# Kernel optimization log

Hardware: AMD Instinct MI355X
Metric: run time of the kernel (lower is better)

## Reference

```python
"""One inference step of a hybrid diffusion / flow-matching backbone (DEPTH layers).

Each layer runs two parallel token mixers on one adaLN-modulated RMS-normalised input:
  A) FNet Fourier mixing over 4 channel groups (real part of the orthonormal DFT over positions x group
     channels; latent positions are the 2-D grid rows x GRID_W columns), then a linear map;
  B) bidirectional Mamba-2 SSD with grouped B/C heads, centred depthwise conv on x/B/C, chunked scans
     (one per direction, separate dt / A parameters, summed), SiLU(z) gate and gated RMSNorm,
     then a branch projection.
The branches are merged with per-channel sigmoid gates and one output projection, followed by an
adaLN-modulated squared-ReLU MLP. Residuals are gated by the adaLN gates. One final RMSNorm.

Context tokens are an un-noised prefix: same weights, modulated by c_ctx, reading only context.
Latent SSD scans start from the cached final context scan state of the same direction.

Inputs:
  x_prompt        (BATCH, SEQ, D_MODEL)            context tokens of new requests
  x_sample        (DEC_BATCH, DEC_SEQ, D_MODEL)    noisy latent tokens (grid DEC_SEQ//GRID_W x GRID_W)
  state_ssm_fwd   (DEC_BATCH, DEPTH, N_HEADS, HEAD_DIM, D_STATE)  cached final forward context scan state
  state_ssm_bwd   (DEC_BATCH, DEPTH, N_HEADS, HEAD_DIM, D_STATE)  cached final backward context scan state
  c               (DEC_BATCH, D_MODEL)             conditioning vector of the latent requests
  c_ctx           (D_MODEL,)                       learned context modulation vector
  weights (stacked with leading DEPTH axis)
Output tuple:
  (y_prompt      (BATCH, SEQ, D_MODEL),
   y_sample      (DEC_BATCH, DEC_SEQ, D_MODEL),
   new_state_fwd (BATCH, DEPTH, N_HEADS, HEAD_DIM, D_STATE),
   new_state_bwd (BATCH, DEPTH, N_HEADS, HEAD_DIM, D_STATE))
"""
import jax, jax.numpy as jnp
from jax import lax
import numpy as np

D_MODEL = 1024
BATCH = 32
SEQ = 256
DEPTH = 1
DEC_BATCH = 2
DEC_SEQ = 2048

GRID_W = 64
F_GROUPS = 4
F_GROUP_W = D_MODEL // 4
F_WIDTH = F_GROUPS * F_GROUP_W
D_INNER = 2 * D_MODEL
HEAD_DIM = 64
N_HEADS = D_INNER // HEAD_DIM
N_BC_GROUPS = 4
HEADS_PER_GROUP = N_HEADS // N_BC_GROUPS
D_STATE = 128
CONV_W = 5
CHUNK = 128
D_FF = 4 * D_MODEL
N_BRANCH = 2
N_MOD = 6
D_XBC = D_INNER + 2 * N_BC_GROUPS * D_STATE
D_IN_PROJ = F_WIDTH + D_INNER + D_XBC + 2 * N_HEADS + N_BRANCH * D_MODEL
SPLITS = (F_WIDTH, F_WIDTH + D_INNER, F_WIDTH + D_INNER + D_XBC,
          F_WIDTH + D_INNER + D_XBC + 2 * N_HEADS)
EPS = 1e-6


def rmsnorm(x, g):
    xf = x.astype(jnp.float32)
    y = xf * lax.rsqrt(jnp.mean(xf * xf, axis=-1, keepdims=True) + EPS)
    return (y * g.astype(jnp.float32)).astype(x.dtype)


def dwconv_centred(u, w, b):
    y = lax.conv_general_dilated(
        u, w[:, None, :].astype(u.dtype), window_strides=(1,),
        padding=[(CONV_W // 2, CONV_W // 2)],
        dimension_numbers=('NWC', 'WIO', 'NWC'), feature_group_count=u.shape[-1])
    return y + b.astype(u.dtype)


def fourier_mix(u, grid):
    b, l, _ = u.shape
    uf = u.astype(jnp.float32).reshape(b, l, F_GROUPS, F_GROUP_W)
    if grid:
        rows = l // GRID_W
        uf = uf.reshape(b, rows, GRID_W, F_GROUPS, F_GROUP_W)
        y = jnp.fft.fftn(uf, axes=(1, 2, 4), norm="ortho").real
    else:
        y = jnp.fft.fftn(uf, axes=(1, 3), norm="ortho").real
    return y.reshape(b, l, F_WIDTH).astype(u.dtype)


def ssd_scan(xh, dt, A, Bm, Cm, h0):
    """Chunked Mamba-2 SSD. xh (b,l,H,P), dt (b,l,H), A (H,), Bm/Cm (b,l,G,N), h0 (b,H,P,N); float32."""
    b, l = xh.shape[:2]
    nc = l // CHUNK
    G, R = N_BC_GROUPS, HEADS_PER_GROUP
    x = xh.reshape(b, nc, CHUNK, G, R, HEAD_DIM)
    dtc = dt.reshape(b, nc, CHUNK, G, R)
    acum = jnp.cumsum(dtc * A.reshape(G, R), axis=2)
    xdt = x * dtc[..., None]
    Bc = Bm.reshape(b, nc, CHUNK, G, D_STATE)
    Cc = Cm.reshape(b, nc, CHUNK, G, D_STATE)
    seg = acum[:, :, :, None] - acum[:, :, None, :]
    lower = jnp.tril(jnp.ones((CHUNK, CHUNK), dtype=bool))[:, :, None, None]
    Lmat = jnp.exp(jnp.where(lower, seg, -jnp.inf))
    cb = jnp.einsum('bcign,bcjgn->bcijg', Cc, Bc)
    y_diag = jnp.einsum('bcijg,bcijgr,bcjgrp->bcigrp', cb, Lmat, xdt)
    decay = jnp.exp(acum[:, :, -1:] - acum)
    states = jnp.einsum('bcjgn,bcjgr,bcjgrp->bcgrpn', Bc, decay, xdt)
    chunk_decay = jnp.exp(acum[:, :, -1])

    def step(h, inp):
        s, dcy = inp
        return h * dcy[..., None, None] + s, h

    h0g = h0.reshape(b, G, R, HEAD_DIM, D_STATE)
    h_fin, h_enter = lax.scan(step, h0g, (jnp.moveaxis(states, 1, 0), jnp.moveaxis(chunk_decay, 1, 0)))
    h_enter = jnp.moveaxis(h_enter, 0, 1)
    y_off = jnp.einsum('bcign,bcgrpn,bcigr->bcigrp', Cc, h_enter, jnp.exp(acum))
    y = (y_diag + y_off).reshape(b, l, N_HEADS, HEAD_DIM)
    return y, h_fin.reshape(b, N_HEADS, HEAD_DIM, D_STATE)


def ssd_mixer(z, xbc, dt_raw, h_f0, h_b0, conv_w, conv_b, dt_bias, A_log, D_skip, norm_g):
    f32 = jnp.float32
    b, l, _ = xbc.shape
    xbc = jax.nn.silu(dwconv_centred(xbc, conv_w, conv_b))
    xs, Bm, Cm = jnp.split(xbc, [D_INNER, D_INNER + N_BC_GROUPS * D_STATE], axis=-1)
    xh = xs.astype(f32).reshape(b, l, N_HEADS, HEAD_DIM)
    Bm = Bm.astype(f32).reshape(b, l, N_BC_GROUPS, D_STATE)
    Cm = Cm.astype(f32).reshape(b, l, N_BC_GROUPS, D_STATE)
    dt = jax.nn.softplus(dt_raw.astype(f32).reshape(b, l, 2, N_HEADS) + dt_bias.astype(f32))
    A = -jnp.exp(A_log.astype(f32))
    y_f, h_f = ssd_scan(xh, dt[:, :, 0], A[0], Bm, Cm, h_f0.astype(f32))
    flip = lambda t: jnp.flip(t, axis=1)
    y_b, h_b = ssd_scan(flip(xh), flip(dt[:, :, 1]), A[1], flip(Bm), flip(Cm), h_b0.astype(f32))
    y = y_f + flip(y_b) + xh * D_skip.astype(f32)[:, None]
    y = y.reshape(b, l, D_INNER) * jax.nn.silu(z.astype(f32))
    return rmsnorm(y, norm_g).astype(z.dtype), h_f, h_b


def layer(x, mod, h_f0, h_b0, grid, norm1_g, w_in, w_fourier, conv_w, conv_b, dt_bias, A_log,
          D_skip, ssd_norm_g, w_ssd_out, w_out, norm2_g, w_ff1, w_ff2):
    shift1, scale1, gate1, shift2, scale2, gate2 = [mod[:, k][:, None] for k in range(N_MOD)]
    h = rmsnorm(x, norm1_g) * (1 + scale1) + shift1
    proj = h @ w_in
    u_f, z, xbc, dt_raw, gates = jnp.split(proj, list(SPLITS), axis=-1)
    y_f = fourier_mix(u_f, grid) @ w_fourier
    y_s, h_f, h_b = ssd_mixer(z, xbc, dt_raw, h_f0, h_b0, conv_w, conv_b, dt_bias, A_log,
                              D_skip, ssd_norm_g)
    y_s = y_s @ w_ssd_out
    g_f, g_s = jnp.split(jax.nn.sigmoid(gates), N_BRANCH, axis=-1)
    x = x + gate1 * ((g_f * y_f + g_s * y_s) @ w_out)
    h2 = rmsnorm(x, norm2_g) * (1 + scale2) + shift2
    x = x + gate2 * (jnp.square(jax.nn.relu(h2 @ w_ff1)) @ w_ff2)
    return x, h_f, h_b


def setup_inputs(seed: int = 0) -> dict:
    key = jax.random.key(seed)
    ks = jax.random.split(key, 32)
    f32 = jnp.float32
    nrm = lambda k, shape, s: jax.random.normal(k, shape, f32) * s
    dt0 = jnp.exp(jax.random.uniform(ks[10], (DEPTH, 2, N_HEADS), f32, np.log(1e-3), np.log(1e-1)))
    return {
        "x_prompt": nrm(ks[0], (BATCH, SEQ, D_MODEL), 1.0),
        "x_sample": nrm(ks[1], (DEC_BATCH, DEC_SEQ, D_MODEL), 1.0),
        "state_ssm_fwd": nrm(ks[2], (DEC_BATCH, DEPTH, N_HEADS, HEAD_DIM, D_STATE), 0.1),
        "state_ssm_bwd": nrm(ks[3], (DEC_BATCH, DEPTH, N_HEADS, HEAD_DIM, D_STATE), 0.1),
        "c": nrm(ks[4], (DEC_BATCH, D_MODEL), 1.0),
        "c_ctx": nrm(ks[5], (D_MODEL,), 1.0),
        "w_mod": nrm(ks[6], (DEPTH, D_MODEL, N_MOD * D_MODEL), D_MODEL ** -0.5),
        "b_mod": nrm(ks[7], (DEPTH, N_MOD * D_MODEL), 0.02),
        "norm1_g": 1.0 + nrm(ks[8], (DEPTH, D_MODEL), 0.02),
        "w_in": nrm(ks[9], (DEPTH, D_MODEL, D_IN_PROJ), D_MODEL ** -0.5),
        "w_fourier": nrm(ks[11], (DEPTH, F_WIDTH, D_MODEL), F_WIDTH ** -0.5),
        "conv_w": nrm(ks[12], (DEPTH, CONV_W, D_XBC), CONV_W ** -0.5),
        "conv_b": nrm(ks[13], (DEPTH, D_XBC), 0.02),
        "dt_bias": dt0 + jnp.log(-jnp.expm1(-dt0)),
        "A_log": jnp.log(jax.random.uniform(ks[14], (DEPTH, 2, N_HEADS), f32, 1.0, 16.0)),
        "D_skip": 1.0 + nrm(ks[15], (DEPTH, N_HEADS), 0.1),
        "ssd_norm_g": 1.0 + nrm(ks[16], (DEPTH, D_INNER), 0.02),
        "w_ssd_out": nrm(ks[17], (DEPTH, D_INNER, D_MODEL), D_INNER ** -0.5),
        "w_out": nrm(ks[18], (DEPTH, D_MODEL, D_MODEL), D_MODEL ** -0.5),
        "norm2_g": 1.0 + nrm(ks[19], (DEPTH, D_MODEL), 0.02),
        "w_ff1": nrm(ks[20], (DEPTH, D_MODEL, D_FF), D_MODEL ** -0.5),
        "w_ff2": nrm(ks[21], (DEPTH, D_FF, D_MODEL), D_FF ** -0.5),
        "final_norm_g": 1.0 + nrm(ks[22], (D_MODEL,), 0.02),
    }


def reference(x_prompt, x_sample, state_ssm_fwd, state_ssm_bwd, c, c_ctx, w_mod, b_mod, norm1_g,
              w_in, w_fourier, conv_w, conv_b, dt_bias, A_log, D_skip, ssd_norm_g, w_ssd_out,
              w_out, norm2_g, w_ff1, w_ff2, final_norm_g):
    bp = x_prompt.shape[0]
    xp, xs = x_prompt, x_sample
    zeros = jnp.zeros((bp, N_HEADS, HEAD_DIM, D_STATE), jnp.float32)
    new_f, new_b = [], []
    for i in range(DEPTH):
        mod_ctx = (jax.nn.silu(c_ctx)[None] @ w_mod[i] + b_mod[i]).reshape(1, N_MOD, D_MODEL)
        mod_lat = (jax.nn.silu(c) @ w_mod[i] + b_mod[i]).reshape(c.shape[0], N_MOD, D_MODEL)
        lw = (norm1_g[i], w_in[i], w_fourier[i], conv_w[i], conv_b[i], dt_bias[i], A_log[i],
              D_skip[i], ssd_norm_g[i], w_ssd_out[i], w_out[i], norm2_g[i], w_ff1[i], w_ff2[i])
        xp, hf, hb = layer(xp, mod_ctx, zeros, zeros, False, *lw)
        new_f.append(hf.astype(x_prompt.dtype))
        new_b.append(hb.astype(x_prompt.dtype))
        xs, _, _ = layer(xs, mod_lat, state_ssm_fwd[:, i], state_ssm_bwd[:, i], True, *lw)
    y_prompt = rmsnorm(xp, final_norm_g)
    y_sample = rmsnorm(xs, final_norm_g)
    new_state_fwd = jnp.stack(new_f, axis=1)
    new_state_bwd = jnp.stack(new_b, axis=1)
    return (y_prompt, y_sample, new_state_fwd, new_state_bwd)
```

## Files before the change

kernel.hip:

```cpp
#include <hip/hip_runtime.h>
#include <hip/hip_cooperative_groups.h>
#include <cstdio>
#include <cstdint>
namespace cg = cooperative_groups;

#ifndef PHMASK
#define PHMASK 0xFFFF
#endif
#define PH_ON(n) ((PHMASK >> (n)) & 1)
#ifndef REPEAT_PH
#define REPEAT_PH -1
#endif
#ifndef ONE_LAUNCH
#define ONE_LAUNCH 1
#endif

typedef unsigned short bf16_t;
typedef short bf16x8 __attribute__((ext_vector_type(8)));
typedef float f32x16 __attribute__((ext_vector_type(16)));

#define NT 512
constexpr int T = 12288, TP = 8192;
constexpr int NPH = 13;
constexpr size_t MiB = 1048576;
// ... 18 lines not shown
constexpr int LDS_ST = 147456;
constexpr int LDS_BYTES = 147472;

struct Params {
    const float* in[23];
    float* out;
    unsigned char* ws;
    int ph_lo, ph_hi;
};

__device__ __forceinline__ int tid_opaque() { int t = (int)__builtin_amdgcn_workitem_id_x(); asm volatile("" : "+v"(t)); return t; }
typedef __bf16 bf16x2v __attribute__((ext_vector_type(2)));
typedef float f32x2v __attribute__((ext_vector_type(2)));
__device__ __forceinline__ unsigned pk2(float lo, float hi) { f32x2v v = {lo, hi}; bf16x2v b = __builtin_convertvector(v, bf16x2v); return __builtin_bit_cast(unsigned, b); }
__device__ __forceinline__ bf16_t f2bf(float f) { return (bf16_t)(pk2(f, f) & 0xffffu); }
__device__ __forceinline__ float bf2f(bf16_t h) { return __uint_as_float(((unsigned)h) << 16); }
__device__ __forceinline__ float sigmf(float v) { return __builtin_amdgcn_rcpf(1.f + __expf(-v)); }
__device__ __forceinline__ float siluf(float v) { return v * sigmf(v); }
__device__ __forceinline__ int rowmap(int reg, int lane) { return (reg & 3) + 8 * (reg >> 2) + 4 * (lane >> 5); }


#define XB_TMO      128
#define XB_XCNT(j)  (256  + 64 * (j))
#define XB_XSUB(j)  (1280 + 64 * (j))
#define XB_XGEN(j)  (2304 + 64 * (j))
#define XB_TOP      3328
#define XB_TOPGEN   3392
#define XCD_BAR_WORDS 3456
#define XB_SPIN_CAP (1u << 18)
#define LAS __attribute__((address_space(3)))
__device__ __forceinline__ unsigned xb_ld(unsigned* p)              { return __hip_atomic_load(p, __ATOMIC_RELAXED, __HIP_MEMORY_SCOPE_AGENT); }
__device__ __forceinline__ unsigned xb_add(unsigned* p, unsigned v) { return __hip_atomic_fetch_add(p, v, __ATOMIC_RELAXED, __HIP_MEMORY_SCOPE_AGENT); }
__device__ __forceinline__ unsigned xb_xcc_id() { return (unsigned)__builtin_amdgcn_s_getreg((3 << 11) | 20) & 0xFu; }
#define XB_SPIN(cond, bar) do { unsigned _sp = 0; while (cond) { __builtin_amdgcn_s_sleep(1); \
    if ((++_sp & 255u) == 0u) { if (xb_ld(&(bar)[XB_TMO])) break; if (_sp > XB_SPIN_CAP) { atomicAdd(&(bar)[XB_TMO], 1u); break; } } } } while (0)
struct XcdBarrier { unsigned* bar; unsigned x; volatile LAS unsigned* st; };
__device__ __forceinline__ XcdBarrier xcd_barrier_post(unsigned* bar, volatile LAS unsigned* st) {
    XcdBarrier b; b.bar = bar; b.x = xb_xcc_id(); b.st = st;
    if (__builtin_amdgcn_workitem_id_x() == 0) (void)xb_add(&bar[XB_XCNT(b.x)], 1u);
    return b;
}
__device__ __forceinline__ void xcd_barrier_complete(unsigned* bar, unsigned x, unsigned& nloc, unsigned& nx) {
    const unsigned G = gridDim.x * gridDim.y * gridDim.z;
    unsigned sum, cnt, mine, sp = 0u;
    for (;;) {
        sum = 0u; cnt = 0u; mine = 0u;
#pragma unroll
        for (unsigned j = 0; j < 16; ++j) { const unsigned c = xb_ld(&bar[XB_XCNT(j)]); sum += c; cnt += (c > 0u) ? 1u : 0u; mine = (j == x) ? c : mine; }
        if (sum == G) break;
        __builtin_amdgcn_s_sleep(1);
        if ((++sp & 255u) == 0u) { if (xb_ld(&bar[XB_TMO])) break; if (sp > XB_SPIN_CAP) { atomicAdd(&bar[XB_TMO], 1u); break; } }
    }
    nloc = mine > 0u ? mine : 1u; nx = cnt > 0u ? cnt : 1u;
}
__device__ __forceinline__ void xcd_barrier(const XcdBarrier& b) {
    asm volatile("s_waitcnt vmcnt(0)" ::: "memory");
    __syncthreads();
    if (__builtin_amdgcn_workitem_id_x() == 0) {
        unsigned* bar = b.bar;
        __builtin_amdgcn_s_waitcnt(0);
        unsigned nloc = b.st[0], nx = b.st[1];
        if (nloc == 0u) { xcd_barrier_complete(bar, b.x, nloc, nx); b.st[0] = nloc; b.st[1] = nx; }
        const unsigned old = xb_add(&bar[XB_XSUB(b.x)], 1u);
        const unsigned gen = old / nloc;
        if (old + 1u == (gen + 1u) * nloc) {
            __builtin_amdgcn_fence(__ATOMIC_RELEASE, "agent");
            asm volatile("s_waitcnt vmcnt(0)" ::: "memory");
            const unsigned og = xb_add(&bar[XB_TOP], 1u);
            const unsigned tg = og / nx;
            if (og + 1u == (tg + 1u) * nx) xb_add(&bar[XB_TOPGEN], 1u);
            else XB_SPIN(xb_ld(&bar[XB_TOPGEN]) == tg, bar);
            __builtin_amdgcn_fence(__ATOMIC_ACQUIRE, "agent");
            xb_add(&bar[XB_XGEN(b.x)], 1u);
            asm volatile("s_waitcnt vmcnt(0)" ::: "memory");
        } else {
            XB_SPIN(xb_ld(&bar[XB_XGEN(b.x)]) == gen, bar);
            __builtin_amdgcn_fence(__ATOMIC_ACQUIRE, "agent");
            asm volatile("s_waitcnt vmcnt(0)" ::: "memory");
        }
    }
    __syncthreads();
}

template <int MI, int BK = 64, int NI = 2, int WR = 4>
__device__ __forceinline__ void gemm_mainloop(f32x16 (&acc)[MI][NI], const bf16_t* __restrict__ A, int lda, const bf16_t* __restrict__ Bt, int ldb, int K, unsigned char* lds) {
    constexpr int WC = 8 / WR;
    constexpr int BM = 32 * MI * WR, BN = 32 * NI * WC;
    constexpr int RS = (BK + 8) * 2;
    constexpr int VPR = BK / 8;
    constexpr int RPP = NT / VPR;
    constexpr int NA = BM / RPP, NB = BN / RPP;
    constexpr int ABYTES = BM * RS, BBYTES = BN * RS, STAGE = ABYTES + BBYTES;
    static_assert(NA >= 2 && NA <= 4 && NB >= 2 && NB <= 4 && BM % RPP == 0 && BN % RPP == 0, "tile config");
    const int tid = tid_opaque(), lane = tid & 63, wid = tid >> 6, wr = wid / WC, wc = wid % WC;
    const int lr = tid / VPR, lk = tid % VPR;
    uint4 ra0, ra1, ra2, ra3, rb0, rb1, rb2, rb3;
    const bf16_t* Ap = A + (size_t)lr * lda + lk * 8;
    const bf16_t* Bp = Bt + (size_t)lr * ldb + lk * 8;
    const int nk = K / BK;
    const int wo = lr * RS + lk * 16;
#define G_LOAD(k0) { ra0 = *(const uint4*)(Ap + (k0)); ra1 = *(const uint4*)(Ap + (size_t)RPP * lda + (k0)); \
        if (NA >= 3) ra2 = *(const uint4*)(Ap + (size_t)(2 * RPP) * lda + (k0)); \
        if (NA >= 4) ra3 = *(const uint4*)(Ap + (size_t)(3 * RPP) * lda + (k0)); \
        rb0 = *(const uint4*)(Bp + (k0)); rb1 = *(const uint4*)(Bp + (size_t)RPP * ldb + (k0)); \
        if (NB >= 3) rb2 = *(const uint4*)(Bp + (size_t)(2 * RPP) * ldb + (k0)); \
        if (NB >= 4) rb3 = *(const uint4*)(Bp + (size_t)(3 * RPP) * ldb + (k0)); }
#define S_STORE(buf) { *(uint4*)((buf) + wo) = ra0; *(uint4*)((buf) + wo + RPP * RS) = ra1; \
        if (NA >= 3) *(uint4*)((buf) + wo + 2 * RPP * RS) = ra2; \
        if (NA >= 4) *(uint4*)((buf) + wo + 3 * RPP * RS) = ra3; \
        *(uint4*)((buf) + ABYTES + wo) = rb0; *(uint4*)((buf) + ABYTES + wo + RPP * RS) = rb1; \
        if (NB >= 3) *(uint4*)((buf) + ABYTES + wo + 2 * RPP * RS) = rb2; \
        if (NB >= 4) *(uint4*)((buf) + ABYTES + wo + 3 * RPP * RS) = rb3; }
    ra2 = ra3 = rb2 = rb3 = make_uint4(0, 0, 0, 0);
    __syncthreads();
    G_LOAD(0)
    S_STORE(lds)
    __syncthreads();
    const int aoff = (wr * 32 * MI + (lane & 31)) * RS + (lane >> 5) * 16;
    const int boff = ABYTES + (wc * 32 * NI + (lane & 31)) * RS + (lane >> 5) * 16;
#pragma unroll 1
    for (int kt = 0; kt < nk; ++kt) {
        unsigned char* cur = lds + (kt & 1) * STAGE;
        unsigned char* nxt = lds + ((kt + 1) & 1) * STAGE;
        const bool more = (kt + 1 < nk);
        if (more) { const int k0 = (kt + 1) * BK; G_LOAD(k0) }
#pragma unroll
        for (int ks = 0; ks < BK / 16; ++ks) {
            bf16x8 af[MI], bfr[NI];
#pragma unroll
            for (int mi = 0; mi < MI; ++mi) af[mi] = *(const bf16x8*)(cur + aoff + mi * 32 * RS + ks * 32);
#pragma unroll
            for (int ni = 0; ni < NI; ++ni) bfr[ni] = *(const bf16x8*)(cur + boff + ni * 32 * RS + ks * 32);
#pragma unroll
            for (int mi = 0; mi < MI; ++mi)
#pragma unroll
                for (int ni = 0; ni < NI; ++ni) acc[mi][ni] = __builtin_amdgcn_mfma_f32_32x32x16_bf16(af[mi], bfr[ni], acc[mi][ni], 0, 0, 0);
        }
        if (more) S_STORE(nxt)
        __syncthreads();
    }
#undef G_LOAD
#undef S_STORE
}

template <int MI, int NI = 2>
__device__ __forceinline__ void zero_acc(f32x16 (&acc)[MI][NI]) {
#pragma unroll
    for (int mi = 0; mi < MI; ++mi)
#pragma unroll
        for (int ni = 0; ni < NI; ++ni)
#pragma unroll
            for (int r = 0; r < 16; ++r) acc[mi][ni][r] = 0.f;
}

template <int MI, int NI = 2, int WR = 4, class F>
__device__ __forceinline__ void for_each_acc(f32x16 (&acc)[MI][NI], int row0, int col0, F f) {
    constexpr int WC = 8 / WR;
    const int lane = tid_opaque() & 63, wid = tid_opaque() >> 6, wr = wid / WC, wc = wid % WC;
#pragma unroll
    for (int mi = 0; mi < MI; ++mi)
#pragma unroll
        for (int ni = 0; ni < NI; ++ni) {
            const int col = col0 + wc * 32 * NI + ni * 32 + (lane & 31);
            const int rb = row0 + wr * 32 * MI + mi * 32 + 4 * (lane >> 5);
#pragma unroll
            for (int r = 0; r < 16; ++r) { float v = acc[mi][ni][r]; f(rb + (r & 3) + 8 * (r >> 2), col, v); acc[mi][ni][r] = v; }
        }
}

template <class F>
__device__ __forceinline__ void for_tiles(int n_mt, int n_nt, F f) {
    const int G = gridDim.x, b = blockIdx.x;
    const bool ok = ((G & 7) == 0) && ((n_mt & 7) == 0);
    const int xcd = ok ? (b & 7) : 0, mul = ok ? 8 : 1, mpx = ok ? (n_mt >> 3) : n_mt;
    const int t0 = ok ? (b >> 3) : b, tstep = ok ? (G >> 3) : G, ntot = mpx * n_nt;
#pragma unroll 1
    for (int t = t0; t < ntot; t += tstep) f(xcd + mul * (t % mpx), t / mpx);
}

__device__ __forceinline__ const float* xrow(const Params& p, int t) { return t < TP ? p.in[0] + (size_t)t * 1024 : p.in[1] + (size_t)(t - TP) * 1024; }
__device__ __forceinline__ int modidx(int t) { return t < TP ? 0 : 1 + ((t - TP) >> 11); }

__device__ __forceinline__ void phase_prep(const Params& p, unsigned char* lds) {
    const int tid = tid_opaque();
    float* mod = (float*)(p.ws + WS_MOD);
    constexpr int N_GEMV = 96, N_TR = 5136, N_ZERO = 1, N_TAB = 32 + 32 + 2048;
    constexpr int NITEMS = N_GEMV + N_TR + N_ZERO + N_TAB;
    for (int item = blockIdx.x; item < NITEMS; item += gridDim.x) {
        if (item < N_GEMV) {
            float* sv = (float*)lds;
            float* part = sv + 3072;
            __syncthreads();
            for (int i = tid; i < 3072; i += NT) { const int r = i >> 10, k = i & 1023; const float v = (r == 0) ? p.in[5][k] : p.in[4][(r - 1) * 1024 + k]; sv[i] = siluf(v); }
            __syncthreads();
            const int col = tid & 63, kq = tid >> 6, col0 = item * 64;
            const float* w = p.in[6] + (size_t)(kq * 128) * 6144 + col0 + col;
            float a0 = 0.f, a1 = 0.f, a2 = 0.f;
#pragma unroll 8
            for (int k = 0; k < 128; ++k) { const float wv = w[(size_t)k * 6144]; const int kk = kq * 128 + k; a0 += sv[kk] * wv; a1 += sv[1024 + kk] * wv; a2 += sv[2048 + kk] * wv; }
            part[(kq * 3 + 0) * 64 + col] = a0; part[(kq * 3 + 1) * 64 + col] = a1; part[(kq * 3 + 2) * 64 + col] = a2;
            __syncthreads();
            if (tid < 192) { const int r = tid >> 6, c = tid & 63; float s = p.in[7][col0 + c];
                for (int q = 0; q < 8; ++q) s += part[(q * 3 + r) * 64 + c];
                mod[r * 6144 + col0 + c] = s; }
        } else if (item < N_GEMV + N_TR) {
            int tI = item - N_GEMV; const float* src; bf16_t* dst; int K, N;
            if (tI < 2064) { src = p.in[9]; dst = (bf16_t*)(p.ws + WS_WIN); K = 1024; N = 8256; }
            else if (tI < 2320) { tI -= 2064; src = p.in[10]; dst = (bf16_t*)(p.ws + WS_WF); K = 1024; N = 1024; }
            else if (tI < 2832) { tI -= 2320; src = p.in[17]; dst = (bf16_t*)(p.ws + WS_WSO); K = 2048; N = 1024; }
            else if (tI < 3088) { tI -= 2832; src = p.in[18]; dst = (bf16_t*)(p.ws + WS_WO); K = 1024; N = 1024; }
            else if (tI < 4112) { tI -= 3088; src = p.in[20]; dst = (bf16_t*)(p.ws + WS_W1); K = 1024; N = 4096; }
            else { tI -= 4112; src = p.in[21]; dst = (bf16_t*)(p.ws + WS_W2); K = 4096; N = 1024; }
            const int nkt = K >> 6; const int k0 = (tI % nkt) * 64, n0 = (tI / nkt) * 64;
            bf16_t* ts = (bf16_t*)lds;
            __syncthreads();
#pragma unroll
            for (int i = 0; i < 2; ++i) { const int idx = tid + i * NT, kr = idx >> 4, nv = idx & 15;
                const float4 v = *(const float4*)(src + (size_t)(k0 + kr) * N + n0 + nv * 4);
                ts[(nv * 4 + 0) * 72 + kr] = f2bf(v.x); ts[(nv * 4 + 1) * 72 + kr] = f2bf(v.y); ts[(nv * 4 + 2) * 72 + kr] = f2bf(v.z); ts[(nv * 4 + 3) * 72 + kr] = f2bf(v.w); }
            __syncthreads();
            { const int n = tid >> 3, kv = tid & 7; *(uint4*)(dst + (size_t)(n0 + n) * K + k0 + kv * 8) = *(const uint4*)(ts + n * 72 + kv * 8); }
        } else if (item < N_GEMV + N_TR + N_ZERO) {
            uint4* d = (uint4*)(p.ws + WS_WIN + (size_t)8256 * 1024 * 2);
            for (int i = tid; i < 64 * 1024 * 2 / 16; i += NT) d[i] = make_uint4(0, 0, 0, 0);
        } else {
            const int tb = item - (N_GEMV + N_TR + N_ZERO);
            unsigned pk[4];
            bf16_t* dst; size_t e0;
            if (tb < 32) { dst = (bf16_t*)(p.ws + WS_CSC); e0 = (size_t)tb * 4096 + tid * 8;
#pragma unroll
                for (int j = 0; j < 8; j += 2) { float v[2];
                    for (int u = 0; u < 2; ++u) { const int e = (int)e0 + j + u, m = e >> 8, k = e & 255, cs = m >> 8, chp = m & 255; const float ang = (float)((chp * k) & 255) * (1.f / 128.f);
                        v[u] = (cs == 0 ? cospif(ang) : sinpif(ang)) * 0.0625f; }
                    pk[j >> 1] = pk2(v[0], v[1]); }
            } else if (tb < 64) { dst = (bf16_t*)(p.ws + WS_A256); e0 = (size_t)(tb - 32) * 4096 + tid * 8;
#pragma unroll
                for (int j = 0; j < 8; j += 2) { float v[2];
                    for (int u = 0; u < 2; ++u) { const int e = (int)e0 + j + u, lp = e >> 9, kk = e & 511, cs = kk >> 8, l = kk & 255; const float ang = (float)((lp * l) & 255) * (1.f / 128.f);
                        v[u] = (cs == 0 ? cospif(ang) : -sinpif(ang)) * 0.0625f; }
                    pk[j >> 1] = pk2(v[0], v[1]); }
            } else { dst = (bf16_t*)((unsigned char*)p.out + DO_APOS); e0 = (size_t)(tb - 64) * 4096 + tid * 8;
#pragma unroll
                for (int j = 0; j < 8; j += 2) { float v[2];
                    for (int u = 0; u < 2; ++u) { const int e = (int)e0 + j + u, lp = e >> 12, kk = e & 4095, cs = kk >> 11, l = kk & 2047;
                        const int r = l >> 6, c = l & 63, rp = lp >> 6, cp = lp & 63; const float ang = (float)((2 * r * rp + c * cp) & 63) * (1.f / 32.f);
                        v[u] = (cs == 0 ? cospif(ang) : -sinpif(ang)) * 0.02209708691f; }
                    pk[j >> 1] = pk2(v[0], v[1]); }
            }
            *(uint4*)(dst + e0) = make_uint4(pk[0], pk[1], pk[2], pk[3]);
        }
    }
}

__device__ __forceinline__ void phase_norm(const Params& p, int which) {
    const int lane = tid_opaque() & 63, wid = tid_opaque() >> 6;
    const float* mod = (const float*)(p.ws + WS_MOD);
    const float* g = which == 0 ? p.in[8] : (which == 1 ? p.in[19] : p.in[22]);
    bf16_t* dst = which == 0 ? (bf16_t*)((unsigned char*)p.out + DO_H1) : (bf16_t*)(p.ws + WS_H2);
    for (int t = blockIdx.x * 8 + wid; t < T; t += gridDim.x * 8) {
        const float* src = which == 0 ? xrow(p, t) : p.out + (size_t)t * 1024;
        float4 v[4]; float ss = 0.f;
#pragma unroll
        for (int i = 0; i < 4; ++i) { v[i] = *(const float4*)(src + i * 256 + lane * 4); ss += v[i].x * v[i].x + v[i].y * v[i].y + v[i].z * v[i].z + v[i].w * v[i].w; }
#pragma unroll
        for (int o = 32; o > 0; o >>= 1) ss += __shfl_xor(ss, o);
        const float rstd = rsqrtf(ss * (1.f / 1024.f) + 1e-6f);
        if (which == 2) {
#pragma unroll
            for (int i = 0; i < 4; ++i) { const int c = i * 256 + lane * 4; const float4 gg = *(const float4*)(g + c);
                float4 o; o.x = v[i].x * rstd * gg.x; o.y = v[i].y * rstd * gg.y; o.z = v[i].z * rstd * gg.z; o.w = v[i].w * rstd * gg.w;
                *(float4*)(p.out + (size_t)t * 1024 + c) = o; }
        } else {
            const float* mrow = mod + modidx(t) * 6144 + (which == 0 ? 0 : 3072);
#pragma unroll
            for (int i = 0; i < 4; ++i) { const int c = i * 256 + lane * 4; const float4 gg = *(const float4*)(g + c);
                const float4 sh = *(const float4*)(mrow + c), sc = *(const float4*)(mrow + 1024 + c);
                const float o0 = v[i].x * rstd * gg.x * (1.f + sc.x) + sh.x, o1 = v[i].y * rstd * gg.y * (1.f + sc.y) + sh.y;
                const float o2 = v[i].z * rstd * gg.z * (1.f + sc.z) + sh.z, o3 = v[i].w * rstd * gg.w * (1.f + sc.w) + sh.w;
                *(uint2*)(dst + (size_t)t * 1024 + c) = make_uint2(pk2(o0, o1), pk2(o2, o3)); }
        }
    }
}

__device__ __forceinline__ void phase_inproj(const Params& p, unsigned char* lds) {
    const bf16_t* h1 = (const bf16_t*)((unsigned char*)p.out + DO_H1);
    const bf16_t* W = (const bf16_t*)(p.ws + WS_WIN);
    bf16_t* uf = (bf16_t*)((unsigned char*)p.out + DO_UF);
    bf16_t* zs = (bf16_t*)(p.ws + WS_ZS);
    bf16_t* xbc = (bf16_t*)(p.ws + WS_XBC);
    float* dtb = (float*)(p.ws + WS_DTB);
    bf16_t* gates = (bf16_t*)((unsigned char*)p.out + DO_GATES);
    const float* dt_bias = p.in[13];
    auto epi = [&](const f32x16& a, int rb, int cb, int lane) {
        if (cb >= 8256) return;
        if (cb >= 6144 && cb < 6208) {
            const int j = cb - 6144 + (lane & 31); const float bias = dt_bias[j];
#pragma unroll
            for (int r = 0; r < 16; ++r) { const float x = a[r] + bias; dtb[(size_t)(rb + (r & 3) + 8 * (r >> 2)) * 64 + j] = x > 20.f ? x : log1pf(__expf(x)); }
        } else {
            bf16_t* dst; int ld, c0; bool sg = false;
            if (cb < 1024) { dst = uf; ld = 1024; c0 = cb; }
            else if (cb < 3072) { dst = zs; ld = 2048; c0 = cb - 1024; }
            else if (cb < 6144) { dst = xbc; ld = 3072; c0 = cb - 3072; }
            else { dst = gates; ld = 2048; c0 = cb - 6208; sg = true; }
            bf16_t* dp = dst + (size_t)rb * ld + c0 + (lane & 31);
            if (sg) {
#pragma unroll
                for (int r = 0; r < 16; ++r) dp[(size_t)((r & 3) + 8 * (r >> 2)) * ld] = f2bf(sigmf(a[r]));
            } else {
#pragma unroll
                for (int r = 0; r < 16; ++r) dp[(size_t)((r & 3) + 8 * (r >> 2)) * ld] = f2bf(a[r]);
            }
        }
    };
    for_tiles(48, 32, [&](int mt, int nt) {
        f32x16 acc[2][4]; zero_acc<2, 4>(acc);
        gemm_mainloop<2, 64, 4>(acc, h1 + (size_t)mt * 256 * 1024, 1024, W + (size_t)nt * 256 * 1024, 1024, 1024, lds);
        const int lane = tid_opaque() & 63, wid = tid_opaque() >> 6, wr = wid >> 1, wc = wid & 1;
#pragma unroll
        for (int mi = 0; mi < 2; ++mi)
#pragma unroll
            for (int ni = 0; ni < 4; ++ni)
                epi(acc[mi][ni], mt * 256 + wr * 64 + mi * 32 + 4 * (lane >> 5), __builtin_amdgcn_readfirstlane(nt * 256 + wc * 128 + ni * 32), lane);
    });
    for (int mt = (int)gridDim.x - 1 - (int)blockIdx.x; mt < 48; mt += gridDim.x) {
        f32x16 acc[2][2]; zero_acc<2>(acc);
        gemm_mainloop<2>(acc, h1 + (size_t)mt * 256 * 1024, 1024, W + (size_t)8192 * 1024, 1024, 1024, lds);
        const int lane = tid_opaque() & 63, wid = tid_opaque() >> 6, wr = wid >> 1, wc = wid & 1;
#pragma unroll
        for (int mi = 0; mi < 2; ++mi)
#pragma unroll
            for (int ni = 0; ni < 2; ++ni)
                epi(acc[mi][ni], mt * 256 + wr * 64 + mi * 32 + 4 * (lane >> 5), __builtin_amdgcn_readfirstlane(8192 + wc * 64 + ni * 32), lane);
    }
}

struct ConvPre { uint4 v0, v1, v2; float w; };
__device__ __forceinline__ void conv_prefetch(const Params& p, int item, int tid, ConvPre& r) {
    const int q = item / 48, sl = item % 48;
    const int sstart = q < 64 ? (q >> 1) * 256 : TP + ((q - 64) >> 4) * 2048;
    const int send = sstart + (q < 64 ? 256 : 2048);
    const int t0 = q * 128;
    const bf16_t* xbc = (const bf16_t*)(p.ws + WS_XBC);
    r.v0 = r.v1 = r.v2 = make_uint4(0, 0, 0, 0); r.w = 0.f;
    { const int idx = tid, row = idx >> 3, v = idx & 7; const int t = t0 - 2 + row; if (t >= sstart && t < send) r.v0 = *(const uint4*)(xbc + (size_t)t * 3072 + sl * 64 + v * 8); }
    { const int idx = tid + NT, row = idx >> 3, v = idx & 7; const int t = t0 - 2 + row; if (t >= sstart && t < send) r.v1 = *(const uint4*)(xbc + (size_t)t * 3072 + sl * 64 + v * 8); }
    { const int idx = tid + 2 * NT, row = idx >> 3, v = idx & 7; const int t = t0 - 2 + row; if (idx < 132 * 8 && t >= sstart && t < send) r.v2 = *(const uint4*)(xbc + (size_t)t * 3072 + sl * 64 + v * 8); }
    if (tid < 320) r.w = p.in[11][(tid >> 6) * 3072 + sl * 64 + (tid & 63)];
    else if (tid < 384) r.w = p.in[12][sl * 64 + (tid - 320)];
}

__device__ __forceinline__ void conv_item(const Params& p, int item, int next_item, ConvPre& pre, unsigned char* lds) {
    const int tid = tid_opaque();
    const int q = item / 48, sl = item % 48;
    bf16_t* sIn = (bf16_t*)lds;
    bf16_t* sOut = (bf16_t*)(lds + 132 * 144);
    float* sW = (float*)(lds + 132 * 144 + 128 * 144);
    __syncthreads();
    { const int idx = tid; *(uint4*)(sIn + (idx >> 3) * 72 + (idx & 7) * 8) = pre.v0; }
    { const int idx = tid + NT; *(uint4*)(sIn + (idx >> 3) * 72 + (idx & 7) * 8) = pre.v1; }
    { const int idx = tid + 2 * NT; if (idx < 132 * 8) *(uint4*)(sIn + (idx >> 3) * 72 + (idx & 7) * 8) = pre.v2; }
    if (tid < 384) sW[tid] = pre.w;
// ... 381 lines not shown
            const bf16x8 bb = *(const bf16x8*)(sC + (wn * 32 + l31) * 272 + ko);
            const bf16x8 axf = *(const bf16x8*)(sXwF + (wp * 32 + l31) * 272 + ko);
            const bf16x8 axb = *(const bf16x8*)(sXwB + (wp * 32 + l31) * 272 + ko);
            accF = __builtin_amdgcn_mfma_f32_32x32x16_bf16(axf, bb, accF, 0, 0, 0);
            accB = __builtin_amdgcn_mfma_f32_32x32x16_bf16(axb, bb, accB, 0, 0, 0);
        }
    }
    if (BETA) {
        bf16_t* yp = yssd + (size_t)t0 * 2048 + h * 64 + wc * 32 + l31;
#pragma unroll
        for (int r = 0; r < 16; ++r) { const int i = wr * 32 + rowmap(r, lane); yp[(size_t)i * 2048] = f2bf(yo[r]); }
    }
    piF = pF;
    __syncthreads();
}

__device__ __forceinline__ void ssd_prompt_item(const Params& p, int seq, int h, unsigned char* lds) {
    const int lane = tid_opaque() & 63, wid = tid_opaque() >> 6, wp = wid >> 2, wn = wid & 3, l31 = lane & 31;
    const float AnegF = -__expf(p.in[14][h]), AnegB = -__expf(p.in[14][32 + h]), Dh = p.in[15][h];
    const int q0 = seq * 2;
    f32x16 SF1, SB, SF0, zero;
#pragma unroll
    for (int r = 0; r < 16; ++r) { SF1[r] = 0.f; SB[r] = 0.f; SF0[r] = 0.f; zero[r] = 0.f; }
    float piF1 = 1.f, piF0 = 1.f;
    ssd_cstep<true, false>(p, lds, q0 + 1, h, AnegF, AnegB, Dh, zero, 0, false, SF1, SB, piF1);
    ssd_cstep<true, true>(p, lds, q0, h, AnegF, AnegB, Dh, SB, 1, true, SF0, SB, piF0);
    {
        float* dstF = p.out + (size_t)T * 1024 + (size_t)(seq * 32 + h) * 8192;
        float* dstB = dstF + 8388608;
#pragma unroll
        for (int r = 0; r < 16; ++r) { const int o = (wp * 32 + rowmap(r, lane)) * 128 + wn * 32 + l31; dstF[o] = SF0[r] * piF1 + SF1[r]; dstB[o] = SB[r]; }
    }
    ssd_cstep<false, true>(p, lds, q0 + 1, h, AnegF, AnegB, Dh, SF0, 0, false, SF1, SB, piF0);
}

__device__ __forceinline__ void phase_ssd(const Params& p, unsigned char* lds) {
    const int G = gridDim.x, b = blockIdx.x;
    const bool bal = (G == 256);
    if (!bal || b < 128) {
#pragma unroll 1
        for (int v = b; v < 128; v += G) ssd_item(p, 32 + (v >> 6), v & 31, (v >> 5) & 1, lds);
    }
    const int p0 = bal ? (b < 128 ? 1024 : (b - 128) * 8) : b, pstep = bal ? 1 : G, pend = bal ? (b < 128 ? 1024 : (b - 128) * 8 + 8) : 1024;
#pragma unroll 1
    for (int pi = p0; pi < pend; pi += pstep) ssd_prompt_item(p, pi >> 5, pi & 31, lds);
}

__device__ __forceinline__ void phase_combine(const Params& p) {
    const int lane = tid_opaque() & 63, wid = tid_opaque() >> 6;
    bf16_t* yssd = (bf16_t*)(p.ws + WS_YSSD);
    const bf16_t* zs = (const bf16_t*)(p.ws + WS_ZS);
    const bf16_t* ysb2 = (const bf16_t*)(p.ws + WS_YSB2);
    const float* g = p.in[16];
    for (int t = blockIdx.x * 8 + wid; t < T; t += gridDim.x * 8) {
        float y[32]; float ss = 0.f;
#pragma unroll
        for (int i = 0; i < 4; ++i) { const int c = i * 512 + lane * 8;
            const uint4 a = *(const uint4*)(yssd + (size_t)t * 2048 + c), b = *(const uint4*)(zs + (size_t)t * 2048 + c);
            uint4 a2 = make_uint4(0u, 0u, 0u, 0u);
            if (t >= TP) a2 = *(const uint4*)(ysb2 + (size_t)(t - TP) * 2048 + c);
            const unsigned aw[4] = {a.x, a.y, a.z, a.w}, bw[4] = {b.x, b.y, b.z, b.w}, cw[4] = {a2.x, a2.y, a2.z, a2.w};
#pragma unroll
            for (int u = 0; u < 4; ++u) { const float y0 = (__uint_as_float(aw[u] << 16) + __uint_as_float(cw[u] << 16)) * siluf(__uint_as_float(bw[u] << 16)), y1 = (__uint_as_float(aw[u] & 0xffff0000u) + __uint_as_float(cw[u] & 0xffff0000u)) * siluf(__uint_as_float(bw[u] & 0xffff0000u));
                y[i * 8 + 2 * u] = y0; y[i * 8 + 2 * u + 1] = y1; ss += y0 * y0 + y1 * y1; } }
#pragma unroll
        for (int o = 32; o > 0; o >>= 1) ss += __shfl_xor(ss, o);
        const float rstd = rsqrtf(ss * (1.f / 2048.f) + 1e-6f);
#pragma unroll
        for (int i = 0; i < 4; ++i) { const int c = i * 512 + lane * 8; const float4 g0 = *(const float4*)(g + c), g1 = *(const float4*)(g + c + 4);
            *(uint4*)(yssd + (size_t)t * 2048 + c) = make_uint4(pk2(y[i * 8] * rstd * g0.x, y[i * 8 + 1] * rstd * g0.y), pk2(y[i * 8 + 2] * rstd * g0.z, y[i * 8 + 3] * rstd * g0.w),
                                                                pk2(y[i * 8 + 4] * rstd * g1.x, y[i * 8 + 5] * rstd * g1.y), pk2(y[i * 8 + 6] * rstd * g1.z, y[i * 8 + 7] * rstd * g1.w)); }
    }
}

__device__ __forceinline__ void phase_merge(const Params& p, unsigned char* lds) {
    const bf16_t* yfm = (const bf16_t*)(p.ws + WS_YFM);
    const bf16_t* ys = (const bf16_t*)(p.ws + WS_YSSD);
    const bf16_t* wf = (const bf16_t*)(p.ws + WS_WF);
    const bf16_t* wso = (const bf16_t*)(p.ws + WS_WSO);
    const bf16_t* gates = (const bf16_t*)((unsigned char*)p.out + DO_GATES);
    bf16_t* m = (bf16_t*)(p.ws + WS_M);
    for_tiles(64, 4, [&](int mt, int nt) {
        f32x16 acc[3][2]; zero_acc<3, 2>(acc);
        gemm_mainloop<3, 64, 2, 2>(acc, yfm + (size_t)mt * 192 * 1024, 1024, wf + (size_t)nt * 256 * 1024, 1024, 1024, lds);
        for_each_acc<3, 2, 2>(acc, mt * 192, nt * 256, [&](int row, int col, float& v) { m[(size_t)row * 1024 + col] = f2bf(v * bf2f(gates[(size_t)row * 2048 + col])); });
        zero_acc<3, 2>(acc);
        gemm_mainloop<3, 64, 2, 2>(acc, ys + (size_t)mt * 192 * 2048, 2048, wso + (size_t)nt * 256 * 2048, 2048, 2048, lds);
        for_each_acc<3, 2, 2>(acc, mt * 192, nt * 256, [&](int row, int col, float& v) {
            bf16_t* d = m + (size_t)row * 1024 + col; *d = f2bf(bf2f(*d) + v * bf2f(gates[(size_t)row * 2048 + 1024 + col])); });
    });
}

__device__ __forceinline__ void phase_out(const Params& p, unsigned char* lds) {
    const bf16_t* m = (const bf16_t*)(p.ws + WS_M);
    const bf16_t* wo = (const bf16_t*)(p.ws + WS_WO);
    const float* mod = (const float*)(p.ws + WS_MOD);
    for_tiles(64, 4, [&](int mt, int nt) {
        f32x16 acc[3][2]; zero_acc<3, 2>(acc);
        gemm_mainloop<3, 64, 2, 2>(acc, m + (size_t)mt * 192 * 1024, 1024, wo + (size_t)nt * 256 * 1024, 1024, 1024, lds);
        for_each_acc<3, 2, 2>(acc, mt * 192, nt * 256, [&](int row, int col, float& v) {
            p.out[(size_t)row * 1024 + col] = xrow(p, row)[col] + mod[modidx(row) * 6144 + 2048 + col] * v; });
    });
}

__device__ __forceinline__ void phase_ff1(const Params& p, unsigned char* lds) {
    const bf16_t* h2 = (const bf16_t*)(p.ws + WS_H2);
    const bf16_t* w1 = (const bf16_t*)(p.ws + WS_W1);
    bf16_t* f = (bf16_t*)(p.ws + WS_F);
    for_tiles(48, 16, [&](int mt, int nt) {
        f32x16 acc[2][4]; zero_acc<2, 4>(acc);
        gemm_mainloop<2, 64, 4>(acc, h2 + (size_t)mt * 256 * 1024, 1024, w1 + (size_t)nt * 256 * 1024, 1024, 1024, lds);
        for_each_acc<2, 4>(acc, mt * 256, nt * 256, [&](int row, int col, float& v) { const float r = v > 0.f ? v : 0.f; f[(size_t)row * 4096 + col] = f2bf(r * r); });
    });
}

__device__ __forceinline__ void phase_ff2(const Params& p, unsigned char* lds) {
    const bf16_t* f = (const bf16_t*)(p.ws + WS_F);
    const bf16_t* w2 = (const bf16_t*)(p.ws + WS_W2);
    const float* mod = (const float*)(p.ws + WS_MOD);
    for_tiles(64, 4, [&](int mt, int nt) {
        f32x16 acc[3][2]; zero_acc<3, 2>(acc);
        gemm_mainloop<3, 64, 2, 2>(acc, f + (size_t)mt * 192 * 4096, 4096, w2 + (size_t)nt * 256 * 4096, 4096, 4096, lds);
        for_each_acc<3, 2, 2>(acc, mt * 192, nt * 256, [&](int row, int col, float& v) {
            float* d = p.out + (size_t)row * 1024 + col; *d = *d + mod[modidx(row) * 6144 + 5120 + col] * v; });
    });
}

__global__ void __launch_bounds__(NT) fwd_megakernel(Params p) {
    extern __shared__ __attribute__((aligned(16))) unsigned char lds[];
    cg::grid_group grid = cg::this_grid();
    if (__builtin_amdgcn_workitem_id_x() == 0) *(uint4*)(lds + LDS_ST) = make_uint4(0u, 0u, 0u, 0u);
    __syncthreads();
    XcdBarrier xb = xcd_barrier_post((unsigned*)(p.ws + WS_BAR), (volatile LAS unsigned*)(lds + LDS_ST));
#define RUN(k, call) if (PH_ON(k) && p.ph_lo <= (k) && (k) < p.ph_hi) { call; } if ((k) == REPEAT_PH) { call; } if (p.ph_lo <= (k) && (k) + 1 < p.ph_hi) { if ((k) == 0) grid.sync(); else xcd_barrier(xb); }
    RUN(0, phase_prep(p, lds))
    RUN(1, phase_norm(p, 0))
    RUN(2, phase_inproj(p, lds))
    RUN(3, phase_conv_f1(p, lds))
    RUN(4, phase_f1(p, lds))
    RUN(5, phase_f2(p, lds))
    RUN(6, phase_ssd(p, lds))
    RUN(7, phase_combine(p))
    RUN(8, phase_merge(p, lds))
    RUN(9, phase_out(p, lds))
    RUN(10, phase_norm(p, 1))
    RUN(11, phase_ff1(p, lds))
    RUN(12, phase_ff2(p, lds))
    if (PH_ON(13) && p.ph_lo <= 13 && 13 < p.ph_hi) phase_norm(p, 2);
}

extern "C" void kernel_launch(void* const* d_in, const int* in_sizes, int n_in, void* d_out, int out_size, void* d_ws, size_t ws_size, hipStream_t stream) {
    static int grid_blocks = 0;
    if (grid_blocks == 0) {
        if (n_in != 23 || ws_size < WS_END || out_size != T * 1024 + 2 * 8388608) { fprintf(stderr, "kernel_launch: unexpected shapes (n_in %d, ws %zu, out %d)\n", n_in, ws_size, out_size); grid_blocks = -1; return; }
        int dev = 0, cus = 0, per_cu = 0;
        (void)hipGetDevice(&dev);
        (void)hipDeviceGetAttribute(&cus, hipDeviceAttributeMultiprocessorCount, dev);
        if (hipFuncSetAttribute((const void*)fwd_megakernel, hipFuncAttributeMaxDynamicSharedMemorySize, LDS_BYTES) != hipSuccess) { fprintf(stderr, "kernel_launch: hipFuncSetAttribute failed\n"); grid_blocks = -1; return; }
        if (hipOccupancyMaxActiveBlocksPerMultiprocessor(&per_cu, (const void*)fwd_megakernel, NT, LDS_BYTES) != hipSuccess || per_cu < 1) { fprintf(stderr, "kernel_launch: occupancy query failed (%d)\n", per_cu); grid_blocks = -1; return; }
        grid_blocks = cus * per_cu;
    }
    if (grid_blocks < 0) return;
    Params p{};
    for (int i = 0; i < 23; ++i) p.in[i] = (const float*)d_in[i];
    p.out = (float*)d_out; p.ws = (unsigned char*)d_ws;
    if (hipMemsetAsync((unsigned char*)d_ws + WS_BAR, 0, XCD_BAR_WORDS * 4, stream) != hipSuccess) { fprintf(stderr, "kernel_launch: memset failed\n"); return; }
#if ONE_LAUNCH
    p.ph_lo = 0; p.ph_hi = NPH + 1;
    void* args[] = {&p};
    hipError_t e = hipLaunchCooperativeKernel((const void*)fwd_megakernel, dim3(grid_blocks), dim3(NT), args, LDS_BYTES, stream);
    if (e != hipSuccess) fprintf(stderr, "cooperative launch failed: %s (grid %d)\n", hipGetErrorString(e), grid_blocks);
#else
    for (int ph = 0; ph <= NPH; ++ph) {
        p.ph_lo = ph; p.ph_hi = ph + 1;
        hipLaunchKernelGGL(fwd_megakernel, dim3(grid_blocks), dim3(NT), LDS_BYTES, stream, p);
    }
#endif
}
```

Baseline: 1.321 ms.

## Transpose MFMA operands for vectorized GEMM epilogues, widen prep GEMV, pair norm rows

Swaps the MFMA A/B operands in the merge, out and ff2 GEMMs so each lane holds four consecutive output columns of one row. A new float4 epilogue then does vectorized loads and stores of gates, residuals and modulation in place of scalar strided accesses. Separately, the modulation GEMV is split into twice as many narrower items, and the RMSNorm phase processes two rows per wave so more loads are in flight. The transposed accumulator layout must line up with the new epilogue indexing, so any mismatch there would give wrong results.

```diff
diff --git a/kernel.hip b/kernel.hip
--- a/kernel.hip
+++ b/kernel.hip
@@ -124,7 +124,7 @@
     __syncthreads();
 }
 
-template <int MI, int BK = 64, int NI = 2, int WR = 4>
+template <int MI, int BK = 64, int NI = 2, int WR = 4, bool TR = false>
 __device__ __forceinline__ void gemm_mainloop(f32x16 (&acc)[MI][NI], const bf16_t* __restrict__ A, int lda, const bf16_t* __restrict__ Bt, int ldb, int K, unsigned char* lds) {
     constexpr int WC = 8 / WR;
     constexpr int BM = 32 * MI * WR, BN = 32 * NI * WC;
@@ -176,7 +176,9 @@
 #pragma unroll
             for (int mi = 0; mi < MI; ++mi)
 #pragma unroll
-                for (int ni = 0; ni < NI; ++ni) acc[mi][ni] = __builtin_amdgcn_mfma_f32_32x32x16_bf16(af[mi], bfr[ni], acc[mi][ni], 0, 0, 0);
+                for (int ni = 0; ni < NI; ++ni)
+                    acc[mi][ni] = TR ? __builtin_amdgcn_mfma_f32_32x32x16_bf16(bfr[ni], af[mi], acc[mi][ni], 0, 0, 0)
+                                     : __builtin_amdgcn_mfma_f32_32x32x16_bf16(af[mi], bfr[ni], acc[mi][ni], 0, 0, 0);
         }
         if (more) S_STORE(nxt)
         __syncthreads();
@@ -209,6 +211,27 @@
             for (int r = 0; r < 16; ++r) { float v = acc[mi][ni][r]; f(rb + (r & 3) + 8 * (r >> 2), col, v); acc[mi][ni][r] = v; }
         }
 }
+
+template <int MI, int NI = 2, int WR = 4, class F>
+__device__ __forceinline__ void for_each_acc4(f32x16 (&acc)[MI][NI], int row0, int col0, F f) {
+    constexpr int WC = 8 / WR;
+    const int lane = tid_opaque() & 63, wid = tid_opaque() >> 6, wr = wid / WC, wc = wid % WC;
+#pragma unroll
+    for (int mi = 0; mi < MI; ++mi)
+#pragma unroll
+        for (int ni = 0; ni < NI; ++ni) {
+            const int row = row0 + wr * 32 * MI + mi * 32 + (lane & 31);
+            const int cb = col0 + wc * 32 * NI + ni * 32 + 4 * (lane >> 5);
+#pragma unroll
+            for (int g = 0; g < 4; ++g) {
+                float4 v = make_float4(acc[mi][ni][4 * g], acc[mi][ni][4 * g + 1], acc[mi][ni][4 * g + 2], acc[mi][ni][4 * g + 3]);
+                f(row, cb + 8 * g, v);
+                acc[mi][ni][4 * g] = v.x; acc[mi][ni][4 * g + 1] = v.y; acc[mi][ni][4 * g + 2] = v.z; acc[mi][ni][4 * g + 3] = v.w;
+            }
+        }
+}
+__device__ __forceinline__ float4 bf4_to_f4(uint2 u) { return make_float4(__uint_as_float(u.x << 16), __uint_as_float(u.x & 0xffff0000u), __uint_as_float(u.y << 16), __uint_as_float(u.y & 0xffff0000u)); }
+__device__ __forceinline__ uint2 f4_to_bf4(float4 v) { return make_uint2(pk2(v.x, v.y), pk2(v.z, v.w)); }
 
 template <class F>
 __device__ __forceinline__ void for_tiles(int n_mt, int n_nt, F f) {
@@ -226,7 +249,7 @@
 __device__ __forceinline__ void phase_prep(const Params& p, unsigned char* lds) {
     const int tid = tid_opaque();
     float* mod = (float*)(p.ws + WS_MOD);
-    constexpr int N_GEMV = 96, N_TR = 5136, N_ZERO = 1, N_TAB = 32 + 32 + 2048;
+    constexpr int N_GEMV = 192, N_TR = 5136, N_ZERO = 1, N_TAB = 32 + 32 + 2048;
     constexpr int NITEMS = N_GEMV + N_TR + N_ZERO + N_TAB;
     for (int item = blockIdx.x; item < NITEMS; item += gridDim.x) {
         if (item < N_GEMV) {
@@ -235,15 +258,15 @@
             __syncthreads();
             for (int i = tid; i < 3072; i += NT) { const int r = i >> 10, k = i & 1023; const float v = (r == 0) ? p.in[5][k] : p.in[4][(r - 1) * 1024 + k]; sv[i] = siluf(v); }
             __syncthreads();
-            const int col = tid & 63, kq = tid >> 6, col0 = item * 64;
-            const float* w = p.in[6] + (size_t)(kq * 128) * 6144 + col0 + col;
+            const int col = tid & 31, kq = tid >> 5, col0 = item * 32;
+            const float* w = p.in[6] + (size_t)(kq * 64) * 6144 + col0 + col;
             float a0 = 0.f, a1 = 0.f, a2 = 0.f;
-#pragma unroll 8
-            for (int k = 0; k < 128; ++k) { const float wv = w[(size_t)k * 6144]; const int kk = kq * 128 + k; a0 += sv[kk] * wv; a1 += sv[1024 + kk] * wv; a2 += sv[2048 + kk] * wv; }
-            part[(kq * 3 + 0) * 64 + col] = a0; part[(kq * 3 + 1) * 64 + col] = a1; part[(kq * 3 + 2) * 64 + col] = a2;
+#pragma unroll 16
+            for (int k = 0; k < 64; ++k) { const float wv = w[(size_t)k * 6144]; const int kk = kq * 64 + k; a0 += sv[kk] * wv; a1 += sv[1024 + kk] * wv; a2 += sv[2048 + kk] * wv; }
+            part[(kq * 3 + 0) * 32 + col] = a0; part[(kq * 3 + 1) * 32 + col] = a1; part[(kq * 3 + 2) * 32 + col] = a2;
             __syncthreads();
-            if (tid < 192) { const int r = tid >> 6, c = tid & 63; float s = p.in[7][col0 + c];
-                for (int q = 0; q < 8; ++q) s += part[(q * 3 + r) * 64 + c];
+            if (tid < 96) { const int r = tid >> 5, c = tid & 31; float s = p.in[7][col0 + c];
+                for (int q = 0; q < 16; ++q) s += part[(q * 3 + r) * 32 + c];
                 mod[r * 6144 + col0 + c] = s; }
         } else if (item < N_GEMV + N_TR) {
             int tI = item - N_GEMV; const float* src; bf16_t* dst; int K, N;
@@ -299,27 +322,37 @@
     const float* mod = (const float*)(p.ws + WS_MOD);
     const float* g = which == 0 ? p.in[8] : (which == 1 ? p.in[19] : p.in[22]);
     bf16_t* dst = which == 0 ? (bf16_t*)((unsigned char*)p.out + DO_H1) : (bf16_t*)(p.ws + WS_H2);
-    for (int t = blockIdx.x * 8 + wid; t < T; t += gridDim.x * 8) {
-        const float* src = which == 0 ? xrow(p, t) : p.out + (size_t)t * 1024;
-        float4 v[4]; float ss = 0.f;
-#pragma unroll
-        for (int i = 0; i < 4; ++i) { v[i] = *(const float4*)(src + i * 256 + lane * 4); ss += v[i].x * v[i].x + v[i].y * v[i].y + v[i].z * v[i].z + v[i].w * v[i].w; }
-#pragma unroll
-        for (int o = 32; o > 0; o >>= 1) ss += __shfl_xor(ss, o);
-        const float rstd = rsqrtf(ss * (1.f / 1024.f) + 1e-6f);
-        if (which == 2) {
-#pragma unroll
-            for (int i = 0; i < 4; ++i) { const int c = i * 256 + lane * 4; const float4 gg = *(const float4*)(g + c);
-                float4 o; o.x = v[i].x * rstd * gg.x; o.y = v[i].y * rstd * gg.y; o.z = v[i].z * rstd * gg.z; o.w = v[i].w * rstd * gg.w;
-                *(float4*)(p.out + (size_t)t * 1024 + c) = o; }
-        } else {
-            const float* mrow = mod + modidx(t) * 6144 + (which == 0 ? 0 : 3072);
-#pragma unroll
-            for (int i = 0; i < 4; ++i) { const int c = i * 256 + lane * 4; const float4 gg = *(const float4*)(g + c);
-                const float4 sh = *(const float4*)(mrow + c), sc = *(const float4*)(mrow + 1024 + c);
-                const float o0 = v[i].x * rstd * gg.x * (1.f + sc.x) + sh.x, o1 = v[i].y * rstd * gg.y * (1.f + sc.y) + sh.y;
-                const float o2 = v[i].z * rstd * gg.z * (1.f + sc.z) + sh.z, o3 = v[i].w * rstd * gg.w * (1.f + sc.w) + sh.w;
-                *(uint2*)(dst + (size_t)t * 1024 + c) = make_uint2(pk2(o0, o1), pk2(o2, o3)); }
+    for (int t0 = (blockIdx.x * 8 + wid) * 2; t0 < T; t0 += gridDim.x * 16) {
+        float4 v[2][4]; float ss[2] = {0.f, 0.f};
+#pragma unroll
+        for (int u = 0; u < 2; ++u) { const int t = t0 + u; const float* src = which == 0 ? xrow(p, t) : p.out + (size_t)t * 1024;
+#pragma unroll
+            for (int i = 0; i < 4; ++i) v[u][i] = *(const float4*)(src + i * 256 + lane * 4); }
+#pragma unroll
+        for (int u = 0; u < 2; ++u) {
+#pragma unroll
+            for (int i = 0; i < 4; ++i) ss[u] += v[u][i].x * v[u][i].x + v[u][i].y * v[u][i].y + v[u][i].z * v[u][i].z + v[u][i].w * v[u][i].w;
+#pragma unroll
+            for (int o = 32; o > 0; o >>= 1) ss[u] += __shfl_xor(ss[u], o);
+        }
+#pragma unroll
+        for (int u = 0; u < 2; ++u) {
+            const int t = t0 + u;
+            const float rstd = rsqrtf(ss[u] * (1.f / 1024.f) + 1e-6f);
+            if (which == 2) {
+#pragma unroll
+                for (int i = 0; i < 4; ++i) { const int c = i * 256 + lane * 4; const float4 gg = *(const float4*)(g + c);
+                    float4 o; o.x = v[u][i].x * rstd * gg.x; o.y = v[u][i].y * rstd * gg.y; o.z = v[u][i].z * rstd * gg.z; o.w = v[u][i].w * rstd * gg.w;
+                    *(float4*)(p.out + (size_t)t * 1024 + c) = o; }
+            } else {
+                const float* mrow = mod + modidx(t) * 6144 + (which == 0 ? 0 : 3072);
+#pragma unroll
+                for (int i = 0; i < 4; ++i) { const int c = i * 256 + lane * 4; const float4 gg = *(const float4*)(g + c);
+                    const float4 sh = *(const float4*)(mrow + c), sc = *(const float4*)(mrow + 1024 + c);
+                    const float o0 = v[u][i].x * rstd * gg.x * (1.f + sc.x) + sh.x, o1 = v[u][i].y * rstd * gg.y * (1.f + sc.y) + sh.y;
+                    const float o2 = v[u][i].z * rstd * gg.z * (1.f + sc.z) + sh.z, o3 = v[u][i].w * rstd * gg.w * (1.f + sc.w) + sh.w;
+                    *(uint2*)(dst + (size_t)t * 1024 + c) = make_uint2(pk2(o0, o1), pk2(o2, o3)); }
+            }
         }
     }
 }
@@ -867,12 +900,16 @@
     bf16_t* m = (bf16_t*)(p.ws + WS_M);
     for_tiles(64, 4, [&](int mt, int nt) {
         f32x16 acc[3][2]; zero_acc<3, 2>(acc);
-        gemm_mainloop<3, 64, 2, 2>(acc, yfm + (size_t)mt * 192 * 1024, 1024, wf + (size_t)nt * 256 * 1024, 1024, 1024, lds);
-        for_each_acc<3, 2, 2>(acc, mt * 192, nt * 256, [&](int row, int col, float& v) { m[(size_t)row * 1024 + col] = f2bf(v * bf2f(gates[(size_t)row * 2048 + col])); });
+        gemm_mainloop<3, 64, 2, 2, true>(acc, yfm + (size_t)mt * 192 * 1024, 1024, wf + (size_t)nt * 256 * 1024, 1024, 1024, lds);
+        for_each_acc4<3, 2, 2>(acc, mt * 192, nt * 256, [&](int row, int col, float4& v) {
+            const float4 g = bf4_to_f4(*(const uint2*)(gates + (size_t)row * 2048 + col));
+            *(uint2*)(m + (size_t)row * 1024 + col) = f4_to_bf4(make_float4(v.x * g.x, v.y * g.y, v.z * g.z, v.w * g.w)); });
         zero_acc<3, 2>(acc);
-        gemm_mainloop<3, 64, 2, 2>(acc, ys + (size_t)mt * 192 * 2048, 2048, wso + (size_t)nt * 256 * 2048, 2048, 2048, lds);
-        for_each_acc<3, 2, 2>(acc, mt * 192, nt * 256, [&](int row, int col, float& v) {
-            bf16_t* d = m + (size_t)row * 1024 + col; *d = f2bf(bf2f(*d) + v * bf2f(gates[(size_t)row * 2048 + 1024 + col])); });
+        gemm_mainloop<3, 64, 2, 2, true>(acc, ys + (size_t)mt * 192 * 2048, 2048, wso + (size_t)nt * 256 * 2048, 2048, 2048, lds);
+        for_each_acc4<3, 2, 2>(acc, mt * 192, nt * 256, [&](int row, int col, float4& v) {
+            const float4 g = bf4_to_f4(*(const uint2*)(gates + (size_t)row * 2048 + 1024 + col));
+            uint2* d = (uint2*)(m + (size_t)row * 1024 + col); const float4 o = bf4_to_f4(*d);
+            *d = f4_to_bf4(make_float4(o.x + v.x * g.x, o.y + v.y * g.y, o.z + v.z * g.z, o.w + v.w * g.w)); });
     });
 }
 
@@ -882,9 +919,10 @@
     const float* mod = (const float*)(p.ws + WS_MOD);
     for_tiles(64, 4, [&](int mt, int nt) {
         f32x16 acc[3][2]; zero_acc<3, 2>(acc);
-        gemm_mainloop<3, 64, 2, 2>(acc, m + (size_t)mt * 192 * 1024, 1024, wo + (size_t)nt * 256 * 1024, 1024, 1024, lds);
-        for_each_acc<3, 2, 2>(acc, mt * 192, nt * 256, [&](int row, int col, float& v) {
-            p.out[(size_t)row * 1024 + col] = xrow(p, row)[col] + mod[modidx(row) * 6144 + 2048 + col] * v; });
+        gemm_mainloop<3, 64, 2, 2, true>(acc, m + (size_t)mt * 192 * 1024, 1024, wo + (size_t)nt * 256 * 1024, 1024, 1024, lds);
+        for_each_acc4<3, 2, 2>(acc, mt * 192, nt * 256, [&](int row, int col, float4& v) {
+            const float4 x = *(const float4*)(xrow(p, row) + col), g = *(const float4*)(mod + modidx(row) * 6144 + 2048 + col);
+            *(float4*)(p.out + (size_t)row * 1024 + col) = make_float4(x.x + g.x * v.x, x.y + g.y * v.y, x.z + g.z * v.z, x.w + g.w * v.w); });
     });
 }
 
@@ -905,9 +943,10 @@
     const float* mod = (const float*)(p.ws + WS_MOD);
     for_tiles(64, 4, [&](int mt, int nt) {
         f32x16 acc[3][2]; zero_acc<3, 2>(acc);
-        gemm_mainloop<3, 64, 2, 2>(acc, f + (size_t)mt * 192 * 4096, 4096, w2 + (size_t)nt * 256 * 4096, 4096, 4096, lds);
-        for_each_acc<3, 2, 2>(acc, mt * 192, nt * 256, [&](int row, int col, float& v) {
-            float* d = p.out + (size_t)row * 1024 + col; *d = *d + mod[modidx(row) * 6144 + 5120 + col] * v; });
+        gemm_mainloop<3, 64, 2, 2, true>(acc, f + (size_t)mt * 192 * 4096, 4096, w2 + (size_t)nt * 256 * 4096, 4096, 4096, lds);
+        for_each_acc4<3, 2, 2>(acc, mt * 192, nt * 256, [&](int row, int col, float4& v) {
+            float4* d = (float4*)(p.out + (size_t)row * 1024 + col); const float4 x = *d, g = *(const float4*)(mod + modidx(row) * 6144 + 5120 + col);
+            *d = make_float4(x.x + g.x * v.x, x.y + g.y * v.y, x.z + g.z * v.z, x.w + g.w * v.w); });
     });
 }
 
```

New measurement: 1.262 ms. 4.5% less time.
